# Optimization experiments

Hardware: AMD Instinct MI355X
Metric: run time of the kernel (lower is better)

The kernel has to match this reference:

```python
"""Hybrid decoder block (Hymba-style parallel head groups) with adaLN conditioning.

One residual layer:
  x <- x + gate_mix(c) * W_out[ concat( DilatedAttn(h), mLSTM(h) ) ],  h = adaLN(RMSNorm(x); c)
  x <- x + gate_ffn(c) * SwiGLU( adaLN(RMSNorm(x); c) )
The mixing width D_MODEL is split into two head groups fed by ONE combined input projection:
  * dilated sliding-window attention (LongNet mixture of (window, dilation) patterns), NoPE, QK-norm
  * mLSTM matrix memory (xLSTM), chunkwise-parallel with running-max stabiliser
Inputs:  x (BATCH, SEQ, D_MODEL) float32, c (BATCH, D_MODEL) float32, layer parameters stacked over DEPTH.
Output:  (BATCH, SEQ, D_MODEL).
"""
import jax, jax.numpy as jnp
from jax import lax
import numpy as np

D_MODEL = 1024
BATCH = 2
SEQ = 8192
DEPTH = 1

ATTN_WIDTH = D_MODEL // 2
ATTN_HEAD_DIM = 64
N_ATTN_HEADS = ATTN_WIDTH // ATTN_HEAD_DIM
MLSTM_WIDTH = D_MODEL - ATTN_WIDTH
N_MLSTM_HEADS = 4
MLSTM_HEAD_DIM = MLSTM_WIDTH // N_MLSTM_HEADS
MLSTM_CHUNK = 64
CONV_WIDTH = 4
DILATED_PATTERNS = ((128, 1), (512, 4), (2048, 16))
ATTN_BLOCK = 128
ATTN_SCALE = ATTN_HEAD_DIM ** -0.5
D_FF = ((8 * D_MODEL // 3 + 255) // 256) * 256
N_MOD = 6
RMS_EPS = 1e-6
IN_SPLITS = (ATTN_WIDTH, ATTN_WIDTH, ATTN_WIDTH,
             MLSTM_WIDTH, MLSTM_WIDTH, MLSTM_WIDTH,
             MLSTM_WIDTH,
             N_MLSTM_HEADS, N_MLSTM_HEADS)
IN_COLS = sum(IN_SPLITS)


def rms_norm(x, g):
    xf = x.astype(jnp.float32)
    y = xf * lax.rsqrt(jnp.mean(xf * xf, axis=-1, keepdims=True) + RMS_EPS)
    return (y * g.astype(jnp.float32)).astype(x.dtype)


def modulate(h, shift, scale):
    return h * (1 + scale[:, None, :]) + shift[:, None, :]


def causal_short_conv(x, w, b):
    S = x.shape[1]
    xp = jnp.pad(x, ((0, 0), (CONV_WIDTH - 1, 0), (0, 0)))
    y = b
    for j in range(CONV_WIDTH):
        y = y + xp[:, j:j + S] * w[j]
    return y


def dilated_branch(q, k, v, window, dilation):
    """Query t attends to t - j*dilation, j = 0..window//dilation (causal).
    Keys are gathered by stride: positions with equal residue t mod dilation form a
    subsequence on which the pattern is a banded window of window//dilation + 1 keys.
    q,k,v: (B,S,H,Dh). Returns normalised output (B,S,H,Dh) and log-sum-exp (B,S,H)."""
    B, S, H, Dh = q.shape
    n_back = window // dilation
    assert n_back <= ATTN_BLOCK and S % dilation == 0
    L = S // dilation
    nb = -(-L // ATTN_BLOCK)
    Lp = nb * ATTN_BLOCK

    def to_sub(t):
        t = t.reshape(B, L, dilation, H, Dh).transpose(0, 2, 1, 3, 4)
        t = jnp.pad(t, ((0, 0), (0, 0), (0, Lp - L), (0, 0), (0, 0)))
        return t.reshape(B, dilation, nb, ATTN_BLOCK, H, Dh)

    def with_prev(t):
        prev = jnp.pad(t, ((0, 0), (0, 0), (1, 0), (0, 0), (0, 0), (0, 0)))[:, :, :-1]
        return jnp.concatenate([prev, t], axis=3)

    qb = to_sub(q)
    kb = with_prev(to_sub(k))
    vb = with_prev(to_sub(v))
    s = jnp.einsum('brnqhd,brnkhd->brnhqk', qb, kb).astype(jnp.float32)
    qi = jnp.arange(ATTN_BLOCK)[:, None] + ATTN_BLOCK
    kj = jnp.arange(2 * ATTN_BLOCK)[None, :]
    rel = qi - kj
    band = (rel >= 0) & (rel <= n_back)
    valid = band[None] & ((jnp.arange(nb)[:, None, None] > 0) | (kj[None] >= ATTN_BLOCK))
    s = jnp.where(valid[None, None, :, None], s, -jnp.inf)
    lse = jax.nn.logsumexp(s, axis=-1)
    p = jnp.exp(s - lse[..., None])
    o = jnp.einsum('brnhqk,brnkhd->brnqhd', p.astype(v.dtype), vb)
    o = o.reshape(B, dilation, Lp, H, Dh)[:, :, :L]
    o = o.transpose(0, 2, 1, 3, 4).reshape(B, S, H, Dh)
    lse = lse.transpose(0, 1, 2, 4, 3).reshape(B, dilation, Lp, H)[:, :, :L]
    lse = lse.transpose(0, 2, 1, 3).reshape(B, S, H)
    return o, lse


def dilated_attention(q, k, v):
    """LongNet mixture: every head evaluates all (window, dilation) patterns; outputs are
    combined weighted by their softmax denominators (softmax over per-pattern lse)."""
    outs, lses = [], []
    for window, dilation in DILATED_PATTERNS:
        o, lse = dilated_branch(q, k, v, window, dilation)
        outs.append(o)
        lses.append(lse)
    w = jax.nn.softmax(jnp.stack(lses, axis=0), axis=0)
    return jnp.einsum('pbsh,pbshd->bshd', w.astype(v.dtype), jnp.stack(outs, axis=0))


def mlstm_chunkwise(q, k, v, log_i, log_f):
    """Stabilised mLSTM, chunkwise-parallel.
    q,k,v (B,NH,S,D) float32; log_i (exponential input gate pre-activation) and
    log_f (log sigmoid forget gate) (B,NH,S). Returns h_tilde = C_t q_t / max(|n_t.q_t|, 1)."""
    B, NH, S, D = q.shape
    L = MLSTM_CHUNK
    NC = S // L
    k = k * (D ** -0.5)

    def to_chunks(t):
        return jnp.moveaxis(t.reshape(B, NH, NC, L, *t.shape[3:]), 2, 0)

    xs = (to_chunks(q), to_chunks(k), to_chunks(v), to_chunks(log_i), to_chunks(log_f))
    causal = jnp.tril(jnp.ones((L, L), dtype=bool))

    def step(carry, inp):
        C, n, m = carry
        qc, kc, vc, ic, fc = inp
        b = jnp.cumsum(fc, axis=-1)
        log_d = b[..., :, None] - b[..., None, :] + ic[..., None, :]
        log_d = jnp.where(causal, log_d, -jnp.inf)
        m_inter = b + m[..., None]
        m_t = jnp.maximum(m_inter, jnp.max(log_d, axis=-1))
        d_mat = jnp.exp(log_d - m_t[..., None])
        inter = jnp.exp(m_inter - m_t)
        s_qk = jnp.einsum('bhtd,bhsd->bhts', qc, kc) * d_mat
        num = inter[..., None] * jnp.einsum('bhtd,bhde->bhte', qc, C) + jnp.einsum('bhts,bhse->bhte', s_qk, vc)
        nq = inter * jnp.einsum('bhtd,bhd->bht', qc, n) + jnp.sum(s_qk, axis=-1)
        h = num / jnp.maximum(jnp.abs(nq), jnp.exp(-m_t))[..., None]
        b_last = b[..., -1]
        w_log = b_last[..., None] - b + ic
        m_new = jnp.maximum(b_last + m, jnp.max(w_log, axis=-1))
        w = jnp.exp(w_log - m_new[..., None])
        decay = jnp.exp(b_last + m - m_new)
        C_new = decay[..., None, None] * C + jnp.einsum('bhs,bhsd,bhse->bhde', w, kc, vc)
        n_new = decay[..., None] * n + jnp.einsum('bhs,bhsd->bhd', w, kc)
        return (C_new, n_new, m_new), h

    init = (jnp.zeros((B, NH, D, D), jnp.float32),
            jnp.zeros((B, NH, D), jnp.float32),
            jnp.zeros((B, NH), jnp.float32))
    _, h = lax.scan(step, init, xs)
    return jnp.moveaxis(h, 0, 2).reshape(B, NH, S, D)


def token_mixer(h, w_in, w_conv, b_conv, b_igate, b_fgate, q_norm_g, k_norm_g, mlstm_norm_g, w_out):
    B, S, _ = h.shape
    xin = h @ w_in
    cuts = list(np.cumsum(IN_SPLITS)[:-1])
    qa, ka, va, qm, km, vm, og, ig, fg = jnp.split(xin, cuts, axis=-1)
    qa = rms_norm(qa.reshape(B, S, N_ATTN_HEADS, ATTN_HEAD_DIM), q_norm_g) * ATTN_SCALE
    ka = rms_norm(ka.reshape(B, S, N_ATTN_HEADS, ATTN_HEAD_DIM), k_norm_g)
    va = va.reshape(B, S, N_ATTN_HEADS, ATTN_HEAD_DIM)
    attn = dilated_attention(qa, ka, va).reshape(B, S, ATTN_WIDTH)
    qkm = jax.nn.silu(causal_short_conv(jnp.concatenate([qm, km], axis=-1), w_conv, b_conv))
    qm, km = jnp.split(qkm, 2, axis=-1)

    def heads(t):
        return t.reshape(B, S, N_MLSTM_HEADS, MLSTM_HEAD_DIM).transpose(0, 2, 1, 3).astype(jnp.float32)

    log_i = (ig + b_igate).astype(jnp.float32).transpose(0, 2, 1)
    log_f = jax.nn.log_sigmoid((fg + b_fgate).astype(jnp.float32)).transpose(0, 2, 1)
    hm = mlstm_chunkwise(heads(qm), heads(km), heads(vm), log_i, log_f)
    hm = hm.transpose(0, 2, 1, 3).astype(h.dtype)
    hm = rms_norm(hm, mlstm_norm_g.reshape(N_MLSTM_HEADS, MLSTM_HEAD_DIM)).reshape(B, S, MLSTM_WIDTH)
    hm = jax.nn.sigmoid(og) * hm
    return jnp.concatenate([attn, hm], axis=-1) @ w_out


def swiglu(h, w_gate, w_up, w_down):
    return (jax.nn.silu(h @ w_gate) * (h @ w_up)) @ w_down


def setup_inputs(seed: int = 0) -> dict:
    key = jax.random.key(seed)
    ks = jax.random.split(key, 20)
    f32 = jnp.float32
    D = D_MODEL

    def nrm(k, shape, scale):
        return jax.random.normal(k, shape, f32) * scale

    b_ada = nrm(ks[15], (DEPTH, N_MOD * D), 0.02)
    gate_cols = jnp.zeros((N_MOD, D), f32).at[2].set(1.0).at[5].set(1.0).reshape(-1)
    b_ada = b_ada + gate_cols
    f_bias = jnp.linspace(3.0, 6.0, N_MLSTM_HEADS, dtype=f32)[None, :]
    return {
        "x": nrm(ks[0], (BATCH, SEQ, D), 1.0),
        "c": nrm(ks[1], (BATCH, D), 1.0),
        "g_mix": 1.0 + nrm(ks[2], (DEPTH, D), 0.02),
        "w_in": nrm(ks[3], (DEPTH, D, IN_COLS), D ** -0.5),
        "w_conv": nrm(ks[4], (DEPTH, CONV_WIDTH, 2 * MLSTM_WIDTH), CONV_WIDTH ** -0.5),
        "b_conv": nrm(ks[5], (DEPTH, 2 * MLSTM_WIDTH), 0.02),
        "b_igate": nrm(ks[6], (DEPTH, N_MLSTM_HEADS), 0.1),
        "b_fgate": f_bias + nrm(ks[7], (DEPTH, N_MLSTM_HEADS), 0.1),
        "q_norm_g": 1.0 + nrm(ks[8], (DEPTH, ATTN_HEAD_DIM), 0.02),
        "k_norm_g": 1.0 + nrm(ks[9], (DEPTH, ATTN_HEAD_DIM), 0.02),
        "mlstm_norm_g": 1.0 + nrm(ks[10], (DEPTH, MLSTM_WIDTH), 0.02),
        "w_out": nrm(ks[11], (DEPTH, D, D), D ** -0.5),
        "g_ffn": 1.0 + nrm(ks[12], (DEPTH, D), 0.02),
        "w_gate": nrm(ks[13], (DEPTH, D, D_FF), D ** -0.5),
        "w_up": nrm(ks[14], (DEPTH, D, D_FF), D ** -0.5),
        "w_down": nrm(ks[16], (DEPTH, D_FF, D), D_FF ** -0.5),
        "w_ada": nrm(ks[17], (DEPTH, D, N_MOD * D), 0.1 * D ** -0.5),
        "b_ada": b_ada,
    }


def reference(x, c, g_mix, w_in, w_conv, b_conv, b_igate, b_fgate, q_norm_g, k_norm_g,
              mlstm_norm_g, w_out, g_ffn, w_gate, w_up, w_down, w_ada, b_ada):
    for l in range(DEPTH):
        mod = jax.nn.silu(c) @ w_ada[l] + b_ada[l]
        sh_m, sc_m, gt_m, sh_f, sc_f, gt_f = jnp.split(mod, N_MOD, axis=-1)
        h = modulate(rms_norm(x, g_mix[l]), sh_m, sc_m)
        y = token_mixer(h, w_in[l], w_conv[l], b_conv[l], b_igate[l], b_fgate[l],
                        q_norm_g[l], k_norm_g[l], mlstm_norm_g[l], w_out[l])
        x = x + gt_m[:, None, :] * y
        h = modulate(rms_norm(x, g_ffn[l]), sh_f, sc_f)
        x = x + gt_f[:, None, :] * swiglu(h, w_gate[l], w_up[l], w_down[l])
    return x
```

## Files before the change

### kernel.hip

```cpp
#include <hip/hip_runtime.h>
#include <cstdio>
#include <cstdint>

namespace pg8 {
#define PG8_LAS __attribute__((address_space(3)))
typedef unsigned short bf16_t;
typedef short bf16x8 __attribute__((ext_vector_type(8)));
typedef float f32x4 __attribute__((ext_vector_type(4)));
typedef unsigned u32x4 __attribute__((ext_vector_type(4)));
constexpr int BM = 256, BK = 64, HALF = 128, HTB = HALF * BK * 2  , STAGE_BYTES = 8 * HTB, NXCD = 8, WGM = 8;

__host__ __device__ __forceinline__ int lds_byte(int r, int c) { const int st = (r >> 4) * 2 + (c >> 5), rr = r & 15, cc = c & 31, ob = rr * 64 + cc * 2; return st * 1024 + (ob ^ (((ob >> 9) & 1) << 5)); }
__host__ __device__ __forceinline__ void stage_rc(int b, int& R, int& C) { const int st = b / 1024, sb = b % 1024, swz = sb ^ (((sb >> 9) & 1) << 5); R = (st >> 1) * 16 + swz / 64; C = (st & 1) * 32 + (swz % 64) / 2; }
__host__ __device__ __forceinline__ int perm32(int rho) { const int n = rho >> 4, i = rho & 15; return 8 * (i >> 2) + 4 * n + (i & 3); }

struct Unit { int pm, pn, half; };
struct Gemm { const bf16_t* A; const bf16_t* Bt; int M, N, K; };

struct StaticOrder {
    int nM, nN, nwg, G, c; bool half_tail;
    __host__ __device__ void init(int M, int N, int G_, int c_, bool half_tail_ = false) { nM = M / BM; nN = N / BM; nwg = nM * nN; G = G_; c = c_; half_tail = half_tail_ && (nwg % G_) * 2 == G_; }
    __host__ __device__ bool next(int i, Unit& u) const {
        long L = (long)i * G + c; u.half = -1;
        if (half_tail && L >= (long)(nwg / G) * G) { if (i > nwg / G) return false; L = (long)(nwg / G) * G + (c >> 1); u.half = c & 1; }
// ... 220 lines not shown
__device__ __forceinline__ float max_x16(float v) { const unsigned b = __builtin_bit_cast(unsigned, v); const u32x2_t r = __builtin_amdgcn_permlane16_swap(b, b, false, false); const unsigned a0 = r[0], a1 = r[1]; return fmaxf(__builtin_bit_cast(float, a0), __builtin_bit_cast(float, a1)); }
__device__ __forceinline__ float max_x32(float v) { const unsigned b = __builtin_bit_cast(unsigned, v); const u32x2_t r = __builtin_amdgcn_permlane32_swap(b, b, false, false); const unsigned a0 = r[0], a1 = r[1]; return fmaxf(__builtin_bit_cast(float, a0), __builtin_bit_cast(float, a1)); }
__device__ __forceinline__ float shfl_x16(float v, int lane) { const unsigned b = __builtin_bit_cast(unsigned, v); const u32x2_t r = __builtin_amdgcn_permlane16_swap(b, b, false, false); const unsigned a0 = r[0], a1 = r[1]; return __builtin_bit_cast(float, (lane & 16) ? a0 : a1); }
__device__ __forceinline__ float shfl_x32(float v, int lane) { const unsigned b = __builtin_bit_cast(unsigned, v); const u32x2_t r = __builtin_amdgcn_permlane32_swap(b, b, false, false); const unsigned a0 = r[0], a1 = r[1]; return __builtin_bit_cast(float, (lane & 32) ? a0 : a1); }
__device__ __forceinline__ float grp8_sum(float v) { v += dppf<DPP_X1>(v); v += dppf<DPP_X2>(v); v += dppf<DPP_HMIR>(v); return v; }
__device__ __forceinline__ float grp16_sum(float v) { v = grp8_sum(v); v += dppf<DPP_MIR>(v); return v; }
__device__ __forceinline__ float wave_sum(float v) { v = grp16_sum(v); v = sum_x16(v); return sum_x32(v); }
__device__ __forceinline__ float lane_bcast(float v, int l) { return __builtin_bit_cast(float, __builtin_amdgcn_readlane(__builtin_bit_cast(int, v), l)); }
__device__ __forceinline__ float wave_scan_sum(float v, int lane) {
    v += dppf<0x111>(v); v += dppf<0x112>(v); v += dppf<0x114>(v); v += dppf<0x118>(v);
    const float s0 = lane_bcast(v, 15), s1 = lane_bcast(v, 31), s2 = lane_bcast(v, 47); const int row = lane >> 4;
    return v + (row == 0 ? 0.f : row == 1 ? s0 : row == 2 ? s0 + s1 : (s0 + s1) + s2);
}
__device__ __forceinline__ float wave_scan_max(float v, int lane) {
    const float ninf = -INFINITY;
    v = fmaxf(v, dppf_old<0x111>(ninf, v)); v = fmaxf(v, dppf_old<0x112>(ninf, v)); v = fmaxf(v, dppf_old<0x114>(ninf, v)); v = fmaxf(v, dppf_old<0x118>(ninf, v));
    const float s0 = lane_bcast(v, 15), s1 = lane_bcast(v, 31), s2 = lane_bcast(v, 47); const int row = lane >> 4;
    return fmaxf(v, row == 0 ? ninf : row == 1 ? s0 : row == 2 ? fmaxf(s0, s1) : fmaxf(fmaxf(s0, s1), s2));
}
__device__ __forceinline__ float silu(float x) { return x / (1.0f + __expf(-x)); }
__device__ __forceinline__ float sigmoidf_(float x) { return 1.0f / (1.0f + __expf(-x)); }
__device__ __forceinline__ float log_sigmoid(float z) { return fminf(z, 0.f) - log1pf(__expf(-fabsf(z))); }

#define XB_TMO      128
#define XB_XCNT(j)  (256  + 64 * (j))
#define XB_XSUB(j)  (1280 + 64 * (j))
#define XB_XGEN(j)  (2304 + 64 * (j))
#define XB_TOP      3328
#define XB_TOPGEN   3392
#define XCD_BAR_WORDS 3456
#define XB_SPIN_CAP (1u << 18)

__device__ __forceinline__ unsigned xb_ld(unsigned* p)              { return __hip_atomic_load(p, __ATOMIC_RELAXED, __HIP_MEMORY_SCOPE_AGENT); }
__device__ __forceinline__ unsigned xb_add(unsigned* p, unsigned v) { return __hip_atomic_fetch_add(p, v, __ATOMIC_RELAXED, __HIP_MEMORY_SCOPE_AGENT); }
__device__ __forceinline__ unsigned xb_xcc_id() { return (unsigned)__builtin_amdgcn_s_getreg((3 << 11) | 20) & 0xFu; }
#define XB_SPIN(cond, bar) do { unsigned _sp = 0; while (cond) { __builtin_amdgcn_s_sleep(1); \
    if ((++_sp & 255u) == 0u) { if (xb_ld(&(bar)[XB_TMO])) break; if (_sp > XB_SPIN_CAP) { atomicAdd(&(bar)[XB_TMO], 1u); break; } } } } while (0)

struct XcdBarrier {
    unsigned* bar; unsigned x;
    volatile LAS unsigned* st;
};

__device__ __forceinline__ XcdBarrier xcd_barrier_post(unsigned* bar, volatile LAS unsigned* st) {
    XcdBarrier b; b.bar = bar; b.x = xb_xcc_id(); b.st = st;
    if (threadIdx.x == 0) (void)xb_add(&bar[XB_XCNT(b.x)], 1u);
    return b;
}
__device__ __forceinline__ void xcd_barrier_complete(unsigned* bar, unsigned x, unsigned& nloc, unsigned& nx) {
    const unsigned G = gridDim.x * gridDim.y * gridDim.z;
    unsigned sum, cnt, mine, sp = 0u;
    for (;;) {
        sum = 0u; cnt = 0u; mine = 0u;
#pragma unroll
        for (unsigned j = 0; j < 16; ++j) { const unsigned c = xb_ld(&bar[XB_XCNT(j)]); sum += c; cnt += (c > 0u) ? 1u : 0u; mine = (j == x) ? c : mine; }
        if (sum == G) break;
        __builtin_amdgcn_s_sleep(1);
        if ((++sp & 255u) == 0u) { if (xb_ld(&bar[XB_TMO])) break; if (sp > XB_SPIN_CAP) { atomicAdd(&bar[XB_TMO], 1u); break; } }
    }
    nloc = mine > 0u ? mine : 1u; nx = cnt > 0u ? cnt : 1u;
}

template <int MODE = 0>
__device__ __forceinline__ void xcd_barrier(const XcdBarrier& b) {
    asm volatile("s_waitcnt vmcnt(0)" ::: "memory");
    __syncthreads();
    if (threadIdx.x < 64) {
        unsigned* bar = b.bar; const int lane = (int)threadIdx.x;
        unsigned gen = 0u;
        if (lane == 0) {
            __builtin_amdgcn_s_waitcnt(0);
            unsigned nloc = b.st[0], nx = b.st[1];
            if (nloc == 0u) { xcd_barrier_complete(bar, b.x, nloc, nx); unsigned mask = 0u;
#pragma unroll
                for (unsigned j = 0; j < 16; ++j) mask |= (xb_ld(&bar[XB_XCNT(j)]) > 0u ? 1u : 0u) << j;
                b.st[0] = nloc; b.st[1] = nx; b.st[2] = mask; }
            const unsigned old = xb_add(&bar[XB_XSUB(b.x)], 1u);
            gen = old / nloc;
            if (old + 1u == (gen + 1u) * nloc) {
                if (!(MODE & 1)) __builtin_amdgcn_fence(__ATOMIC_RELEASE, "agent");
                asm volatile("s_waitcnt vmcnt(0)" ::: "memory");
                xb_add(&bar[XB_XGEN(b.x)], 1u);
            }
        }
        gen = (unsigned)__builtin_amdgcn_readfirstlane((int)gen);
        const bool watch = lane < 16 && ((b.st[2] >> (lane & 15)) & 1u) != 0u;
        unsigned sp = 0u;
        for (;;) {
            const bool ok = !watch || xb_ld(&bar[XB_XGEN(lane & 15)]) > gen;
            if (__all(ok)) break;
            __builtin_amdgcn_s_sleep(4);
            if ((++sp & 255u) == 0u) { if (__builtin_amdgcn_readfirstlane((int)xb_ld(&bar[XB_TMO])) != 0) break; if (sp > XB_SPIN_CAP) { if (lane == 0) atomicAdd(&bar[XB_TMO], 1u); break; } }
        }
        if (!(MODE & 2)) __builtin_amdgcn_fence(__ATOMIC_ACQUIRE, "agent");
        asm volatile("s_waitcnt vmcnt(0)" ::: "memory");
    }
    __syncthreads();
}
struct Frame {
    LAS unsigned char* lds; volatile LAS unsigned* MISC; gu32* ctl;
    int tid, lane, wave, vcu, G;
    const float *x, *c, *g_mix, *w_in, *w_conv, *b_conv, *b_ig, *b_fg, *qn_g, *kn_g, *mn_g, *w_out, *g_ffn, *w_gate, *w_up, *w_down, *w_ada, *b_ada;
    float* out; unsigned char* ws;
};

template <int MODE>
__device__ __forceinline__ void p0_transpose_item(const float* W, int K, int ldw, int nblk, bf16* WT, unsigned wt_bytes, LAS float* scr, int item, int lane) {
    const int kb = item / nblk, nb = item % nblk, k0 = 64 * kb, n0 = 32 * nb;
    float tv[32];
#pragma unroll
    for (int i = 0; i < 32; ++i) tv[i] = __builtin_nontemporal_load(W + (size_t)(k0 + 2 * i + (lane >> 5)) * ldw + n0 + (lane & 31));
#pragma unroll
    for (int i = 0; i < 32; ++i) scr[(2 * i + (lane >> 5)) * 33 + (lane & 31)] = tv[i];
    LDS_WAIT(); asm volatile("" ::: "memory");
    const int c = lane & 7;
#pragma unroll
    for (int j = 0; j < 4; ++j) { const int n = (lane >> 3) + 8 * j; const LAS float* s = scr + (8 * c) * 33 + n;
        v4u o; o.x = pk2(s[0 * 33], s[1 * 33]); o.y = pk2(s[2 * 33], s[3 * 33]); o.z = pk2(s[4 * 33], s[5 * 33]); o.w = pk2(s[6 * 33], s[7 * 33]);
        int row = n0 + n; if (MODE) row = ((row >> 7) << 8) + (row & 127) + (MODE == 2 ? 128 : 0);
        st16_wt(WT, wt_bytes, ((size_t)row * K + k0 + 8 * c) * 2, o); }
    LDS_WAIT(); asm volatile("" ::: "memory");
}
__device__ __forceinline__ void p0_prologue(Frame& F) {
    {
        LAS float* red = (LAS float*)(F.lds + RING_OFF);
        float* mod = (float*)(F.ws + WS_MOD);
        for (int cg = blockIdx.x; cg < 256; cg += F.G) {
            const int n0 = 24 * cg;
            float acc[2][24];
#pragma unroll
            for (int i = 0; i < 24; ++i) { acc[0][i] = 0.f; acc[1][i] = 0.f; }
            for (int k = F.tid; k < D; k += NWAVES * 64) {
                const float s0 = silu(F.c[k]), s1 = silu(F.c[D + k]);
                const f32x4* wr = (const f32x4*)(F.w_ada + (size_t)k * NMOD + n0);
#pragma unroll
                for (int i = 0; i < 6; ++i) { const f32x4 w = __builtin_nontemporal_load(wr + i);
#pragma unroll
                    for (int e = 0; e < 4; ++e) { acc[0][4 * i + e] += s0 * w[e]; acc[1][4 * i + e] += s1 * w[e]; } }
            }
#pragma unroll
            for (int i = 0; i < 24; ++i) { acc[0][i] = wave_sum(acc[0][i]); acc[1][i] = wave_sum(acc[1][i]); }
            if (F.lane == 0) {
#pragma unroll
                for (int i = 0; i < 24; ++i) { red[F.wave * 48 + i] = acc[0][i]; red[F.wave * 48 + 24 + i] = acc[1][i]; } }
            __syncthreads();
            if (F.tid < 48) { float s = 0.f;
#pragma unroll
                for (int w = 0; w < NWAVES; ++w) s += red[w * 48 + F.tid];
                const int b = F.tid / 24, n = n0 + F.tid % 24; mod[b * NMOD + n] = s + F.b_ada[n]; }
            __syncthreads();
        }
    }
}
__device__ __forceinline__ void p0_win_copy(Frame& F) {
    LAS float* scr = (LAS float*)(F.lds + RING_OFF + F.wave * 16384);
    const int gw = F.vcu * NWAVES + F.wave, NGW = F.G * NWAVES;
    constexpr int I_IN = (D / 64) * (NIN / 32);
    bf16* Win_t = (bf16*)(F.ws + WS_WIN);
    for (int it = gw; it < I_IN; it += NGW) p0_transpose_item<0>(F.w_in, D, INC, NIN / 32, Win_t, (unsigned)(NIN * D * 2), scr, it, F.lane);
}
__device__ __forceinline__ void p0_late_weights(Frame& F, int first) {
    LAS float* scr = (LAS float*)(F.lds + RING_OFF + F.wave * 16384);
    const int nwg = F.G - first; if ((int)blockIdx.x < first || nwg <= 0) return;
    const int gw = ((int)blockIdx.x - first) * NWAVES + F.wave, NGW = nwg * NWAVES;
    constexpr int I_OUT = (D / 64) * (D / 32), I_G = (D / 64) * (FF / 32), I_DN = (FF / 64) * (D / 32);
    constexpr int NITEMS = I_OUT + 2 * I_G + I_DN;
    bf16* Wout_t = (bf16*)(F.ws + WS_WOUT); bf16* Wgu_t = (bf16*)(F.ws + WS_WGU); bf16* Wdn_t = (bf16*)(F.ws + WS_WDN);
    for (int it = gw; it < NITEMS; it += NGW) {
        int r = it;
        if (r < I_OUT) { p0_transpose_item<0>(F.w_out, D, D, D / 32, Wout_t, (unsigned)(D * D * 2), scr, r, F.lane); continue; } r -= I_OUT;
        if (r < I_G) { p0_transpose_item<1>(F.w_gate, D, FF, FF / 32, Wgu_t, (unsigned)(NGU * D * 2), scr, r, F.lane); continue; } r -= I_G;
        if (r < I_G) { p0_transpose_item<2>(F.w_up, D, FF, FF / 32, Wgu_t, (unsigned)(NGU * D * 2), scr, r, F.lane); continue; } r -= I_G;
        p0_transpose_item<0>(F.w_down, FF, D, D / 32, Wdn_t, (unsigned)(D * FF * 2), scr, r, F.lane);
    }
}
template <bool GATES, bool SRCB16 = false>
__device__ __forceinline__ void norm_rows(Frame& F, const float* src, const float* g, const float* mshift, const float* mscale, bf16* XN, float* gates) {
    LAS float* gwl = (LAS float*)(F.lds + RING_OFF);
    if (GATES) {
        for (int i = F.tid; i < 8 * D; i += NWAVES * 64) { const int k = i >> 3, j = i & 7; gwl[j * D + k] = F.w_in[(size_t)k * INC + NIN + j]; }
        __syncthreads();
    }
    const int gw = F.vcu * NWAVES + F.wave, NGW = F.G * NWAVES;
    f32x4 gs[4], sh[4]; int bcur = -1;
    for (int m = gw; m < M; m += 2 * NGW) {
        const int m2 = m + NGW; const bool has2 = m2 < M;
        f32x4 v[4], v2[4];
        if (SRCB16) {
            const GAS v2u* xr = (const GAS v2u*)((const bf16*)src + (size_t)m * D) + F.lane; const GAS v2u* xr2 = (const GAS v2u*)((const bf16*)src + (size_t)(has2 ? m2 : m) * D) + F.lane;
#pragma unroll
            for (int j = 0; j < 4; ++j) { const v2u a = xr[64 * j], b2 = xr2[64 * j]; v[j] = (f32x4){bflo(a.x), bfhi(a.x), bflo(a.y), bfhi(a.y)}; v2[j] = (f32x4){bflo(b2.x), bfhi(b2.x), bflo(b2.y), bfhi(b2.y)}; }
        } else {
            const GAS f32x4* xr = (const GAS f32x4*)(src + (size_t)m * D) + F.lane; const GAS f32x4* xr2 = (const GAS f32x4*)(src + (size_t)(has2 ? m2 : m) * D) + F.lane;
#pragma unroll
            for (int j = 0; j < 4; ++j) { v[j] = __builtin_nontemporal_load(xr + 64 * j); v2[j] = __builtin_nontemporal_load(xr2 + 64 * j); }
        }
#pragma unroll 1
        for (int half = 0; half < 2; ++half) {
            if (half == 1 && !has2) break;
            const int mm = half ? m2 : m; const int b = mm / SEQ;
            if (b != bcur) { bcur = b;
#pragma unroll
                for (int j = 0; j < 4; ++j) { const int k0 = 256 * j + 4 * F.lane; gs[j] = *(const f32x4*)(g + k0) * (*(const f32x4*)(mscale + (size_t)b * NMOD + k0) + 1.0f); sh[j] = *(const f32x4*)(mshift + (size_t)b * NMOD + k0); } }
            float ss = 0.f;
#pragma unroll
            for (int j = 0; j < 4; ++j) { if (half) v[j] = v2[j]; ss += (v[j].x * v[j].x + v[j].y * v[j].y) + (v[j].z * v[j].z + v[j].w * v[j].w); }
            const float rstd = 1.0f / sqrtf(wave_sum(ss) * (1.f / D) + RMS_EPS);
            float ga[8];
#pragma unroll
            for (int c = 0; c < 8; ++c) ga[c] = 0.f;
            GAS unsigned long long* o8 = (GAS unsigned long long*)(XN + (size_t)mm * D) + F.lane;
#pragma unroll
            for (int j = 0; j < 4; ++j) {
                const int k0 = 256 * j + 4 * F.lane;
                const f32x4 h = (v[j] * rstd) * gs[j] + sh[j];
                o8[64 * j] = (unsigned long long)pk2(h.x, h.y) | ((unsigned long long)pk2(h.z, h.w) << 32);
                if (GATES) {
#pragma unroll
                    for (int c = 0; c < 8; ++c) { const f32x4 w4 = *(const LAS f32x4*)(gwl + c * D + k0); ga[c] += (h.x * w4.x + h.y * w4.y) + (h.z * w4.z + h.w * w4.w); }
                }
            }
            if (GATES) {
                const bool up = F.lane & 32, b4 = F.lane & 16, b3 = F.lane & 8;
                float k4[4], k2[2];
#pragma unroll
                for (int i = 0; i < 4; ++i) { const float snd = up ? ga[i] : ga[4 + i]; k4[i] = (up ? ga[4 + i] : ga[i]) + shfl_x32(snd, F.lane); }
#pragma unroll
                for (int i = 0; i < 2; ++i) { const float snd = b4 ? k4[i] : k4[2 + i]; k2[i] = (b4 ? k4[2 + i] : k4[i]) + shfl_x16(snd, F.lane); }
                float gv = (b3 ? k2[1] : k2[0]) + dppf<DPP_ROR8>(b3 ? k2[0] : k2[1]);
                gv = grp8_sum(gv);
                if ((F.lane & 7) == 0) { const int c = 4 * (F.lane >> 5) + 2 * ((F.lane >> 4) & 1) + ((F.lane >> 3) & 1);
                    gates[(size_t)mm * 8 + c] = c < 4 ? gv + F.b_ig[c] : log_sigmoid(gv + F.b_fg[c - 4]); }
            }
        }
    }
}
namespace pg8 {
struct EpiResToB16 {
    static constexpr bool PERM = true, AFTER_DRAIN = false;
    const float* base; bf16_t* out; int ldc; const float* gate; int gate_stride; int rows_per_batch; size_t out_bytes;
    __device__ __forceinline__ void operator()(const f32x4 (&acc)[2][2][4][2], const Unit& u, int wr, int wc, int fr, int fq) const {
        const int col0 = u.pn * BM + wc * 32 + 8 * fq; const int b = (u.pm * BM) / rows_per_batch;
        f32x4 gv[2][2];
#pragma unroll
        for (int bj = 0; bj < 2; ++bj)
#pragma unroll
            for (int n = 0; n < 2; ++n) gv[bj][n] = *(const f32x4*)(gate + (size_t)b * gate_stride + col0 + bj * HALF + n * 4);
#pragma unroll
        for (int ai = 0; ai < 2; ++ai)
#pragma unroll
            for (int m = 0; m < 4; ++m) { const size_t off = (size_t)(u.pm * BM + ai * HALF + wr * 64 + m * 16 + fr) * ldc + col0;
#pragma unroll
                for (int bj = 0; bj < 2; ++bj) { const f32x4 b0 = __builtin_nontemporal_load((const f32x4*)(base + off + bj * HALF)), b1 = __builtin_nontemporal_load((const f32x4*)(base + off + bj * HALF + 4));
                    const f32x4 o0 = b0 + gv[bj][0] * acc[ai][bj][m][0], o1 = b1 + gv[bj][1] * acc[ai][bj][m][1];
                    u32x4 w; w.x = cvt_pk_bf16(o0[0], o0[1]); w.y = cvt_pk_bf16(o0[2], o0[3]); w.z = cvt_pk_bf16(o1[0], o1[1]); w.w = cvt_pk_bf16(o1[2], o1[3]);
                    st16_wt(out, (unsigned)out_bytes, (off + bj * HALF) * 2, __builtin_bit_cast(v4u, w)); } }
    }
};
struct EpiResFromB16 {
    static constexpr bool PERM = true, AFTER_DRAIN = false;
    const bf16_t* base; float* out; int ldc; const float* gate; int gate_stride; int rows_per_batch;
    __device__ __forceinline__ void operator()(const f32x4 (&acc)[2][2][4][2], const Unit& u, int wr, int wc, int fr, int fq) const {
        const int col0 = u.pn * BM + wc * 32 + 8 * fq; const int b = (u.pm * BM) / rows_per_batch;
        f32x4 gv[2][2];
#pragma unroll
        for (int bj = 0; bj < 2; ++bj)
#pragma unroll
            for (int n = 0; n < 2; ++n) gv[bj][n] = *(const f32x4*)(gate + (size_t)b * gate_stride + col0 + bj * HALF + n * 4);
#pragma unroll
        for (int ai = 0; ai < 2; ++ai)
#pragma unroll
            for (int m = 0; m < 4; ++m) { const size_t off = (size_t)(u.pm * BM + ai * HALF + wr * 64 + m * 16 + fr) * ldc + col0;
#pragma unroll
                for (int bj = 0; bj < 2; ++bj) { const u32x4 bw = __builtin_nontemporal_load((const u32x4*)(base + off + bj * HALF));
                    const f32x4 b0 = (f32x4){bflo(bw.x), bfhi(bw.x), bflo(bw.y), bfhi(bw.y)}, b1 = (f32x4){bflo(bw.z), bfhi(bw.z), bflo(bw.w), bfhi(bw.w)};
                    __builtin_nontemporal_store(b0 + gv[bj][0] * acc[ai][bj][m][0], (f32x4*)(out + off + bj * HALF)); __builtin_nontemporal_store(b1 + gv[bj][1] * acc[ai][bj][m][1], (f32x4*)(out + off + bj * HALF + 4)); } }
    }
};
}
constexpr int AT_KROWS = 256, AT_KSTR = 144  , AT_VSTR = 144  ;
constexpr int AT_VT_OFF = AT_KROWS * AT_KSTR, AT_BUF = AT_VT_OFF + AT_KROWS * AT_VSTR;
constexpr int AT_RK_OFF = LDSCTL_OFF + 1024;
static_assert(2 * AT_BUF <= LDSCTL_OFF && AT_RK_OFF + 2 * AT_KROWS * 4 <= LDS_BYTES, "attention LDS double buffer");
constexpr int AT_UNITS = 3 * 16 * 64;
struct AtUnit { int p, b, h, r, rho, i0; };
__device__ __forceinline__ AtUnit at_decode(int u) { AtUnit U; U.p = u >> 10; const int bh = (u >> 6) & 15, cb = u & 63; U.b = bh >> 3; U.h = bh & 7;
    const int sh = 2 * U.p; U.r = 1 << sh; const int nbc = 64 >> sh; U.rho = cb / nbc; U.i0 = 128 * (cb % nbc); return U; }
__device__ __forceinline__ void at_prefetch(const Frame& F, const bf16* XIN, int u, v4u (&pk)[4], v4u (&pv)[4], v4u (&pq)[2]) {
    const AtUnit U = at_decode(u); const int w = F.wave, fr = F.lane & 15, g = F.lane >> 4;
    const int kr0 = F.tid >> 3, c = F.tid & 7;
    const bf16* row0 = XIN + ((long)U.b * SEQ + (long)(U.i0 - 128 + kr0) * U.r + U.rho) * NIN + U.h * 64 + 8 * c;
    const long step = (long)64 * U.r * NIN;
#pragma unroll
    for (int it = 0; it < 4; ++it) { pk[it] = (v4u){0u, 0u, 0u, 0u}; pv[it] = (v4u){0u, 0u, 0u, 0u};
        if (U.i0 - 128 + kr0 + 64 * it >= 0) { pk[it] = *(const v4u*)(row0 + it * step + C_KA); pv[it] = *(const v4u*)(row0 + it * step + C_VA); } }
    const bf16* qrow = XIN + ((size_t)U.b * SEQ + (size_t)(U.i0 + 16 * w + fr) * U.r + U.rho) * NIN + C_QA + U.h * 64 + 8 * g;
    pq[0] = *(const v4u*)qrow; pq[1] = *(const v4u*)(qrow + 32);
}
struct AtCarry { bf16x8 qf[2]; };
template <bool CMB>
__device__ __forceinline__ void at_stage(const Frame& F, const bf16* OP, const float* LSE, int u, int buf, const v4u (&pk)[4], const v4u (&pv)[4], const v4u (&pq)[2], const float (&gqk)[16], AtCarry& C) {
    LAS unsigned char* KL = F.lds + RING_OFF + buf * AT_BUF; LAS unsigned char* VL = KL + AT_VT_OFF; LAS float* RK = (LAS float*)(F.lds + AT_RK_OFF) + buf * AT_KROWS;
    const int lane = F.lane, w = F.wave, fr = lane & 15, g = lane >> 4;
    const AtUnit U = at_decode(u);
#pragma unroll
    for (int it = 0; it < 4; ++it) { const int kr = (F.tid >> 3) + 64 * it, c = F.tid & 7;
        const v4u kv = pk[it];
        float ss = 0.f;
#pragma unroll
// ... 331 lines not shown
#pragma unroll 2
              for (int it = 0; it < 4; ++it) { const int s = (tid >> 4) + 32 * it;
                float y[8] = {qw[4][0][0], qw[4][0][1], qw[4][0][2], qw[4][0][3], qw[4][1][0], qw[4][1][1], qw[4][1][2], qw[4][1][3]};
#pragma unroll
                for (int j = 0; j < 4; ++j) { const v4u x = *(const LAS v4u*)(L + G1_RAWQ + (s + j) * G1_RAWQS + c * 16);
                    y[0] += qw[j][0][0] * bflo(x[0]); y[1] += qw[j][0][1] * bfhi(x[0]); y[2] += qw[j][0][2] * bflo(x[1]); y[3] += qw[j][0][3] * bfhi(x[1]);
                    y[4] += qw[j][1][0] * bflo(x[2]); y[5] += qw[j][1][1] * bfhi(x[2]); y[6] += qw[j][1][2] * bflo(x[3]); y[7] += qw[j][1][3] * bfhi(x[3]); }
                v4u o;
#pragma unroll
                for (int e = 0; e < 4; ++e) { float q0 = y[2 * e], q1 = y[2 * e + 1];
                    q0 = q0 * __builtin_amdgcn_rcpf(1.0f + __builtin_amdgcn_exp2f(-1.44269504089f * q0)); q1 = q1 * __builtin_amdgcn_rcpf(1.0f + __builtin_amdgcn_exp2f(-1.44269504089f * q1)); o[e] = pk2(q0, q1); }
                st16_wt(QKc, (unsigned)((size_t)M * 1024 * 2), ((m0 + 128 * st + s) * 1024 + hh * 128 + 8 * c) * 2, o); } }
            { const int c = tid & 15;
              f32x4 cw[5][2];
#pragma unroll
              for (int j = 0; j < 5; ++j) { cw[j][0] = *(const LAS f32x4*)(CW + j * 128 + 8 * c); cw[j][1] = *(const LAS f32x4*)(CW + j * 128 + 8 * c + 4); }
#pragma unroll 2
              for (int it = 0; it < 4; ++it) { const int s = (tid >> 4) + 32 * it;
                const float wsc = WL[128 * st + s];
                float y[8] = {cw[4][0][0], cw[4][0][1], cw[4][0][2], cw[4][0][3], cw[4][1][0], cw[4][1][1], cw[4][1][2], cw[4][1][3]};
#pragma unroll
                for (int j = 0; j < 4; ++j) { const v4u x = *(const LAS v4u*)(L + G1_RAWK + (s + j) * ML_RAWS + c * 16);
                    y[0] += cw[j][0][0] * bflo(x[0]); y[1] += cw[j][0][1] * bfhi(x[0]); y[2] += cw[j][0][2] * bflo(x[1]); y[3] += cw[j][0][3] * bfhi(x[1]);
                    y[4] += cw[j][1][0] * bflo(x[2]); y[5] += cw[j][1][1] * bfhi(x[2]); y[6] += cw[j][1][2] * bflo(x[3]); y[7] += cw[j][1][3] * bfhi(x[3]); }
                v4u o, ow;
#pragma unroll
                for (int e = 0; e < 4; ++e) { float k0 = y[2 * e], k1 = y[2 * e + 1];
                    k0 = k0 * __builtin_amdgcn_rcpf(1.0f + __builtin_amdgcn_exp2f(-1.44269504089f * k0)) * K_SCALE; k1 = k1 * __builtin_amdgcn_rcpf(1.0f + __builtin_amdgcn_exp2f(-1.44269504089f * k1)) * K_SCALE;
                    o[e] = pk2(k0, k1); ow[e] = pk2(k0 * wsc, k1 * wsc); }
                *(LAS v4u*)(L + G1_KWN + s * ML_RS + c * 16) = ow;
                st16_wt(QKc, (unsigned)((size_t)M * 1024 * 2), ((m0 + 128 * st + s) * 1024 + 512 + hh * 128 + 8 * c) * 2, o); } }
            }
            WG_BAR();
            { G1_OPAQUE();
            const LAS unsigned char* kp = L + G1_KWN + (8 * g + (fr >> 2)) * ML_RS + 4 * (fr & 3) * 2;
#pragma unroll
            for (int ks = 0; ks < 4; ++ks) {
                const LAS unsigned char* vp = L + G1_VN + (32 * ks + 8 * g + (fr >> 2)) * ML_RS + (16 * w + 4 * (fr & 3)) * 2;
                const v2u vlo = lds_tr16(vp), vhi = lds_tr16(vp + 4 * ML_RS); const bf16x8 vfrag = __builtin_bit_cast(bf16x8, (v4u){vlo.x, vlo.y, vhi.x, vhi.y});
#pragma unroll
                for (int dt = 0; dt < 8; ++dt) { const v2u lo = lds_tr16(kp + 32 * ks * ML_RS + 32 * dt), hi = lds_tr16(kp + (32 * ks + 4) * ML_RS + 32 * dt);
                    accC[dt] = __builtin_amdgcn_mfma_f32_16x16x32_bf16(__builtin_bit_cast(bf16x8, (v4u){lo.x, lo.y, hi.x, hi.y}), vfrag, accC[dt], 0, 0, 0); }
                const v2u lo = lds_tr16(kp + 32 * ks * ML_RS + 32 * w), hi = lds_tr16(kp + (32 * ks + 4) * ML_RS + 32 * w);
                accN = __builtin_amdgcn_mfma_f32_16x16x32_bf16(__builtin_bit_cast(bf16x8, (v4u){lo.x, lo.y, hi.x, hi.y}), ones, accN, 0, 0, 0);
            }
            }
            WG_BAR();
        }
#pragma unroll
        for (int dt = 0; dt < 8; ++dt) st16_wt(STC, (unsigned)((size_t)ML_UNITS * 16384 * 4), ((size_t)unit * 16384 + ((w * 8 + dt) * 64 + lane) * 4) * 4, __builtin_bit_cast(v4u, accC[dt]));
        if (fr == 0) *(f32x4*)(STN + unit * 128 + 16 * w + 4 * g) = accN;
        if (tid == 0) { STS[unit * 4] = mg; STS[unit * 4 + 1] = Bg; }
#undef G1_PREFETCH
    }
#undef G1_OPAQUE
}
__device__ __forceinline__ void mlstm_scan(Frame& F) {
    float* STC = (float*)(F.ws + WS_STC); float* STN = (float*)(F.ws + WS_STN); float* STS = (float*)(F.ws + WS_STS);
    const int n = 8 * (16384 + 128), stride = F.G * NWAVES * 64;
    for (int idx = (int)blockIdx.x * NWAVES * 64 + F.tid; idx < n; idx += stride) {
        const int bh = idx / (16384 + 128), el = idx % (16384 + 128);
        float m = 0.f, val = 0.f;
        float* const pb = el < 16384 ? STC + (size_t)bh * ML_G * 16384 + el : STN + bh * ML_G * 128 + (el - 16384);
        const int pstr = el < 16384 ? 16384 : 128;
        float xs[ML_G], mgs[ML_G], bgs[ML_G];
#pragma unroll
        for (int gi = 0; gi < ML_G; ++gi) { xs[gi] = pb[(size_t)gi * pstr]; mgs[gi] = STS[(bh * ML_G + gi) * 4]; bgs[gi] = STS[(bh * ML_G + gi) * 4 + 1]; }
#pragma unroll
        for (int gi = 0; gi < ML_G; ++gi) { const int unit = bh * ML_G + gi;
            pb[(size_t)gi * pstr] = val; if (el == 0) STS[unit * 4 + 2] = m;
            const float mn = fmaxf(bgs[gi] + m, mgs[gi]);
            val = __expf(bgs[gi] + m - mn) * val + __expf(mgs[gi] - mn) * xs[gi]; m = mn; }
    }
}
#ifndef P6_ALIGN
#define P6_ALIGN true
#endif
#ifndef P2_ALIGN
#define P2_ALIGN true
#endif
#ifndef GB_MODE
#define GB_MODE 0
#endif
#ifndef REP_LW
#define REP_LW 1
#endif
#ifndef REP_P7
#define REP_P7 1
#endif
#ifndef REP_FB
#define REP_FB 1
#endif
#ifndef REP_BAR_MODE
#define REP_BAR_MODE 0
#endif
#ifndef REP_BAR
#define REP_BAR 0
#endif
#ifndef REP_P0
#define REP_P0 1
#endif
#ifndef REP_P1
#define REP_P1 1
#endif
#ifndef REP_P2
#define REP_P2 1
#endif
#ifndef REP_ML1
#define REP_ML1 1
#endif
#ifndef REP_ATT
#define REP_ATT 1
#endif
#ifndef REP_CMB
#define REP_CMB 1
#endif
#ifndef REP_ML2
#define REP_ML2 1
#endif
#ifndef REP_P4
#define REP_P4 1
#endif
#ifndef REP_P5
#define REP_P5 1
#endif
#ifndef REP_P6
#define REP_P6 1
#endif
struct Args { const float* in[18]; float* out; unsigned char* ws; int ph_lo, ph_hi, li, pad; };
__global__ void __launch_bounds__(NWAVES * 64, 2) blk_fwd(Args args) {
    extern __shared__ __attribute__((aligned(16))) unsigned char lds[];
    Frame F;
    F.lds = (LAS unsigned char*)lds;
    F.MISC = (volatile LAS unsigned*)(F.lds + MISC_OFF);
    F.tid = threadIdx.x; F.lane = F.tid & 63; F.wave = __builtin_amdgcn_readfirstlane(F.tid >> 6);
    F.G = gridDim.x; { const int bx = blockIdx.x; F.vcu = (F.G % 8 == 0) ? (bx % 8) * (F.G / 8) + bx / 8 : bx; }
    unsigned char* ws = args.ws; F.ws = ws;
    F.ctl = (gu32*)(ws + WS_CTL);
    F.x = args.in[0]; F.c = args.in[1]; F.g_mix = args.in[2]; F.w_in = args.in[3]; F.w_conv = args.in[4]; F.b_conv = args.in[5]; F.b_ig = args.in[6]; F.b_fg = args.in[7];
    F.qn_g = args.in[8]; F.kn_g = args.in[9]; F.mn_g = args.in[10]; F.w_out = args.in[11]; F.g_ffn = args.in[12]; F.w_gate = args.in[13]; F.w_up = args.in[14]; F.w_down = args.in[15];
    F.w_ada = args.in[16]; F.b_ada = args.in[17]; F.out = args.out;
    for (int u = F.tid; u < (LDS_BYTES - LDSCTL_OFF) / 4; u += NWAVES * 64) ((LAS unsigned*)(F.lds + LDSCTL_OFF))[u] = 0u;
    __syncthreads();
    const int lo = args.ph_lo, hi = args.ph_hi;
    XcdBarrier bar; bar.bar = (unsigned*)(F.ctl + CW_BAR) + args.li * XCD_BAR_WORDS; bar.x = 0; bar.st = nullptr;
    if (hi - lo > 1) bar = xcd_barrier_post((unsigned*)(F.ctl + CW_BAR) + args.li * XCD_BAR_WORDS, F.MISC + 8);
#define IN(k) (lo <= (k) && (k) < hi)
#define BOTH(k) (IN(k) && IN((k) + 1))
#define GRID_BAR() xcd_barrier<GB_MODE>(bar)
    bf16* Win_t = (bf16*)(ws + WS_WIN); bf16* Wout_t = (bf16*)(ws + WS_WOUT); bf16* Wgu_t = (bf16*)(ws + WS_WGU); bf16* Wdn_t = (bf16*)(ws + WS_WDN);
    bf16* XN = (bf16*)(ws + WS_XN); bf16* XIN = (bf16*)(ws + WS_XIN); bf16* CAT = (bf16*)(ws + WS_CAT); bf16* HB = (bf16*)(ws + WS_H);
    float* mod = (float*)(ws + WS_MOD); float* gates = (float*)(ws + WS_GATES); bf16* X1B = (bf16*)(ws + WS_X1B);

    if (IN(0)) { for (int rep = 0; rep < REP_P0; ++rep) p0_prologue(F); if (BOTH(0)) GRID_BAR(); }
    for (int rep = 0; rep < REP_BAR; ++rep) xcd_barrier<REP_BAR_MODE>(bar);
    if (IN(1)) { p0_win_copy(F); __syncthreads(); for (int rep = 0; rep < REP_P1; ++rep) { norm_rows<true>(F, F.x, F.g_mix, mod + 0 * D, mod + 1 * D, XN, gates); __syncthreads(); } if (BOTH(1)) GRID_BAR(); }
    if (IN(2)) {
        pg8::Gemm g{XN, Win_t, M, NIN, D}; pg8::StaticOrder S; S.init(M, NIN, F.G, (int)blockIdx.x);
        pg8::EpiBf16 E{XIN, NIN, (unsigned)((size_t)M * NIN * 2)};
        for (int rep = 0; rep < REP_P2; ++rep) pg8::gemm_phase<pg8::EpiBf16, pg8::StaticOrder, P2_ALIGN, true>(F.lds + RING_OFF, g, S, E);
        { const int nu = (M / 256) * (NIN / 256); const int first = (nu % F.G) ? (nu % F.G) : 0; __syncthreads(); for (int rep = 0; rep < REP_LW; ++rep) p0_late_weights(F, first); }
        if (BOTH(2)) GRID_BAR();
    }
    if (IN(3)) {
        if (__builtin_amdgcn_readfirstlane((int)threadIdx.x) >= 256) __builtin_amdgcn_s_setprio(1);
        bf16* OP = (bf16*)F.out; float* LSE = (float*)((unsigned char*)F.out + 48 * MiB);
        for (int rep = 0; rep < REP_ML1; ++rep) mlstm_pass1(F, XIN, gates, XN);
        for (int rep = 0; rep < REP_ATT; ++rep) attn_phase<false>(F, XIN, OP, LSE, CAT, 1024, AT_UNITS);
        GRID_BAR();
        mlstm_scan(F);
        for (int rep = 0; rep < REP_CMB; ++rep) attn_phase<true>(F, XIN, OP, LSE, CAT, 0, 1024);
        GRID_BAR();
        for (int rep = 0; rep < REP_ML2; ++rep) mlstm_pass2(F, XIN, XN, gates, CAT);
        __builtin_amdgcn_s_setprio(0);
        if (BOTH(3)) GRID_BAR();
    }
    if (IN(4)) {
        pg8::Gemm g{CAT, Wout_t, M, D, D}; pg8::StaticOrder S; S.init(M, D, F.G, (int)blockIdx.x);
        pg8::EpiResToB16 E{F.x, X1B, D, mod + 2 * D, NMOD, SEQ, (size_t)M * D * 2};
        for (int rep = 0; rep < REP_P4; ++rep) pg8::gemm_phase<pg8::EpiResToB16, pg8::StaticOrder, true, true>(F.lds + RING_OFF, g, S, E);
        if (BOTH(4)) GRID_BAR();
    }
    if (IN(5)) { for (int rep = 0; rep < REP_P5; ++rep) norm_rows<false, true>(F, (const float*)X1B, F.g_ffn, mod + 3 * D, mod + 4 * D, XN, nullptr); if (BOTH(5)) GRID_BAR(); }
    if (IN(6)) {
        pg8::Gemm g{XN, Wgu_t, M, NGU, D}; pg8::StaticOrder S; S.init(M, NGU, F.G, (int)blockIdx.x, true);
        pg8::EpiSwiGLU E{HB, FF, (unsigned)((size_t)M * FF * 2)};
        for (int rep = 0; rep < REP_P6; ++rep) pg8::gemm_phase<pg8::EpiSwiGLU, pg8::StaticOrder, P6_ALIGN, true>(F.lds + RING_OFF, g, S, E);
        if (BOTH(6)) GRID_BAR();
    }
    if (IN(7)) {
        pg8::Gemm g{HB, Wdn_t, M, D, FF}; pg8::StaticOrder S; S.init(M, D, F.G, (int)blockIdx.x);
        pg8::EpiResFromB16 E{X1B, F.out, D, mod + 5 * D, NMOD, SEQ};
        for (int rep = 0; rep < REP_P7; ++rep) pg8::gemm_phase<pg8::EpiResFromB16, pg8::StaticOrder, true, true>(F.lds + RING_OFF, g, S, E);
    }
#undef IN
#undef BOTH
}

extern "C" void kernel_launch(void* const* d_in, const int* in_sizes, int n_in, void* d_out, int out_size, void* d_ws, size_t ws_size, hipStream_t stream) {
    static int grid = 0;
    if (grid == 0) {
        if (n_in != 18 || out_size != M * D || ws_size < WS_END) { fprintf(stderr, "kernel_launch: unexpected shapes n_in %d out %d ws %zu\n", n_in, out_size, ws_size); grid = -1; return; }
        int dev = 0, cus = 0;
        if (hipGetDevice(&dev) != hipSuccess || hipDeviceGetAttribute(&cus, hipDeviceAttributeMultiprocessorCount, dev) != hipSuccess) { grid = -1; return; }
        if (hipFuncSetAttribute((const void*)blk_fwd, hipFuncAttributeMaxDynamicSharedMemorySize, LDS_BYTES) != hipSuccess) { fprintf(stderr, "kernel_launch: hipFuncSetAttribute failed\n"); grid = -1; return; }
        int per_cu = 0;
        if (hipOccupancyMaxActiveBlocksPerMultiprocessor(&per_cu, (const void*)blk_fwd, NWAVES * 64, LDS_BYTES) != hipSuccess || per_cu < 1) { fprintf(stderr, "kernel_launch: occupancy query reports %d workgroups per CU; nothing launched\n", per_cu); (void)hipGetLastError(); grid = -1; return; }
        grid = cus;
    }
    if (grid < 0) return;
    (void)hipMemsetAsync((char*)d_ws + WS_CTL, 0, CTL_ZERO_BYTES, stream);
    Args a{};
    for (int i = 0; i < 18; ++i) a.in[i] = (const float*)d_in[i];
    a.out = (float*)d_out; a.ws = (unsigned char*)d_ws;
    int li = 0;
    auto run = [&](int lo, int hi) { a.ph_lo = lo; a.ph_hi = hi; a.li = li++; hipLaunchKernelGGL(blk_fwd, dim3(grid), dim3(NWAVES * 64), LDS_BYTES, stream, a); };
    run(0, 8);
}
```

Baseline: 605.8 us.

## Split prologue across workgroups: wide adaLN modulation GEMV and parallel W_in transpose

When the grid has 256 workgroups, phase 0 is split: the first 128 workgroups each compute a 48-column slice of the adaLN modulation GEMV, using all threads with vector loads and an LDS reduction, while the other 128 workgroups transpose W_in. The W_in copy is thereby moved out of phase 1, shortening the critical path before the input projection GEMM. It also drops the wave priority boost in the mixer phase. The gain depends on the grid size being exactly 256, and the new path adds extra LDS usage and synchronisation.

```diff
diff --git a/kernel.hip b/kernel.hip
--- a/kernel.hip
+++ b/kernel.hip
@@ -396,9 +396,30 @@
         }
     }
 }
-__device__ __forceinline__ void p0_win_copy(Frame& F) {
+__device__ __forceinline__ void p0_mod_wide(Frame& F, int j) {
+    LAS float* red = (LAS float*)(F.lds + RING_OFF);
+    LAS float* scl = (LAS float*)(F.lds + RING_OFF + 32768);
+    float* mod = (float*)(F.ws + WS_MOD);
+    for (int i = F.tid; i < 2 * D; i += NWAVES * 64) scl[i] = silu(F.c[i]);
+    __syncthreads();
+    const int t = F.tid, q = t % 12, r = t / 12;
+    if (t < 504) {
+        f32x4 a0 = (f32x4){0.f, 0.f, 0.f, 0.f}, a1 = a0;
+        const float* wp = F.w_ada + 48 * j + 4 * q;
+#pragma unroll 5
+        for (int k = r; k < D; k += 42) { const f32x4 w = __builtin_nontemporal_load((const f32x4*)(wp + (size_t)k * NMOD)); a0 += w * scl[k]; a1 += w * scl[D + k]; }
+        *(LAS f32x4*)(red + (r * 12 + q) * 8) = a0; *(LAS f32x4*)(red + (r * 12 + q) * 8 + 4) = a1;
+    }
+    __syncthreads();
+    if (t < 96) { const int b = t / 48, col = t % 48, qq = col >> 2, e = col & 3; float s = 0.f;
+        for (int rr = 0; rr < 42; ++rr) s += red[(rr * 12 + qq) * 8 + b * 4 + e];
+        mod[b * NMOD + 48 * j + col] = s + F.b_ada[48 * j + col]; }
+    __syncthreads();
+}
+__device__ __forceinline__ void p0_win_copy(Frame& F, int wg0, int nwg) {
     LAS float* scr = (LAS float*)(F.lds + RING_OFF + F.wave * 16384);
-    const int gw = F.vcu * NWAVES + F.wave, NGW = F.G * NWAVES;
+    if ((int)blockIdx.x < wg0 || (int)blockIdx.x >= wg0 + nwg) return;
+    const int gw = ((int)blockIdx.x - wg0) * NWAVES + F.wave, NGW = nwg * NWAVES;
     constexpr int I_IN = (D / 64) * (NIN / 32);
     bf16* Win_t = (bf16*)(F.ws + WS_WIN);
     for (int it = gw; it < I_IN; it += NGW) p0_transpose_item<0>(F.w_in, D, INC, NIN / 32, Win_t, (unsigned)(NIN * D * 2), scr, it, F.lane);
@@ -1036,9 +1057,10 @@
     bf16* XN = (bf16*)(ws + WS_XN); bf16* XIN = (bf16*)(ws + WS_XIN); bf16* CAT = (bf16*)(ws + WS_CAT); bf16* HB = (bf16*)(ws + WS_H);
     float* mod = (float*)(ws + WS_MOD); float* gates = (float*)(ws + WS_GATES); bf16* X1B = (bf16*)(ws + WS_X1B);
 
-    if (IN(0)) { for (int rep = 0; rep < REP_P0; ++rep) p0_prologue(F); if (BOTH(0)) GRID_BAR(); }
+    const bool split0 = (F.G == 256);
+    if (IN(0)) { for (int rep = 0; rep < REP_P0; ++rep) { if (!split0) p0_prologue(F); else if (blockIdx.x < 128) p0_mod_wide(F, (int)blockIdx.x); else p0_win_copy(F, 128, 128); } if (BOTH(0)) GRID_BAR(); }
     for (int rep = 0; rep < REP_BAR; ++rep) xcd_barrier<REP_BAR_MODE>(bar);
-    if (IN(1)) { p0_win_copy(F); __syncthreads(); for (int rep = 0; rep < REP_P1; ++rep) { norm_rows<true>(F, F.x, F.g_mix, mod + 0 * D, mod + 1 * D, XN, gates); __syncthreads(); } if (BOTH(1)) GRID_BAR(); }
+    if (IN(1)) { if (!split0) { p0_win_copy(F, 0, F.G); __syncthreads(); } for (int rep = 0; rep < REP_P1; ++rep) { norm_rows<true>(F, F.x, F.g_mix, mod + 0 * D, mod + 1 * D, XN, gates); __syncthreads(); } if (BOTH(1)) GRID_BAR(); }
     if (IN(2)) {
         pg8::Gemm g{XN, Win_t, M, NIN, D}; pg8::StaticOrder S; S.init(M, NIN, F.G, (int)blockIdx.x);
         pg8::EpiBf16 E{XIN, NIN, (unsigned)((size_t)M * NIN * 2)};
@@ -1047,7 +1069,6 @@
         if (BOTH(2)) GRID_BAR();
     }
     if (IN(3)) {
-        if (__builtin_amdgcn_readfirstlane((int)threadIdx.x) >= 256) __builtin_amdgcn_s_setprio(1);
         bf16* OP = (bf16*)F.out; float* LSE = (float*)((unsigned char*)F.out + 48 * MiB);
         for (int rep = 0; rep < REP_ML1; ++rep) mlstm_pass1(F, XIN, gates, XN);
         for (int rep = 0; rep < REP_ATT; ++rep) attn_phase<false>(F, XIN, OP, LSE, CAT, 1024, AT_UNITS);
@@ -1056,7 +1077,6 @@
         for (int rep = 0; rep < REP_CMB; ++rep) attn_phase<true>(F, XIN, OP, LSE, CAT, 0, 1024);
         GRID_BAR();
         for (int rep = 0; rep < REP_ML2; ++rep) mlstm_pass2(F, XIN, XN, gates, CAT);
-        __builtin_amdgcn_s_setprio(0);
         if (BOTH(3)) GRID_BAR();
     }
     if (IN(4)) {
```

Result: faster. 593.9 us (-2.0%).
